# Kernel optimization log

Hardware: AMD Instinct MI355X
Metric: run time of the kernel (lower is better)

The kernel has to match this reference:

```python
"""Hybrid bidirectional encoder trunk: DEPTH parallel-branch residual layers.

Each layer computes
  h = RMSNorm(x)
  [q_lat | kv_lat | k_pe | B | C | u | q_mem | g_attn | g_conv | g_mem | r_attn | r_conv | r_mem] = h @ W_in
  o_attn = MLA(q_lat, kv_lat, k_pe) * silu(g_attn)      (multi-head latent attention, decoupled rotary key, QK-norm)
  o_conv = B * conv3(C * u) * silu(g_conv)               (centred depthwise width-3 short gated convolution)
  o_mem  = XAttn(q_mem, RMSNorm(mem)) * silu(g_mem)     (4-head cross-attention into memory tokens, QK-norm)
  x <- x + W_o( sig(r_attn)*(o_attn W_a) + sig(r_conv)*(o_conv W_c) + sig(r_mem)*(o_mem W_m) )

Inputs : x (BATCH, SEQ, D_MODEL) f32, mem (BATCH, MEM_LEN, D_MODEL) f32,
         positions (BATCH, SEQ) int32, per-layer parameters stacked on a leading DEPTH axis.
Output : (BATCH, SEQ, D_MODEL).
"""
import jax, jax.numpy as jnp
from jax import lax
import numpy as np

D_MODEL = 1024
BATCH = 2
SEQ = 16384
DEPTH = 4

MEM_LEN = 256
N_HEADS_MLA = 8
QK_NOPE_DIM = 64
QK_ROPE_DIM = 32
QK_HEAD_DIM = QK_NOPE_DIM + QK_ROPE_DIM
V_HEAD_DIM = 64
Q_LORA_RANK = 3 * D_MODEL // 8
KV_LORA_RANK = D_MODEL // 4
MLA_WIDTH = N_HEADS_MLA * V_HEAD_DIM
CONV_WIDTH = D_MODEL // 2
CONV_K = 3
N_HEADS_MEM = 4
MEM_HEAD_DIM = 128
MEM_WIDTH = N_HEADS_MEM * MEM_HEAD_DIM

N_BRANCH = 3
ROPE_BASE = 10000.0
Q_BLOCK = 128
EPS = 1e-6

IN_SIZES = (Q_LORA_RANK, KV_LORA_RANK, QK_ROPE_DIM,
            CONV_WIDTH, CONV_WIDTH, CONV_WIDTH,
            MEM_WIDTH,
            MLA_WIDTH, CONV_WIDTH, MEM_WIDTH,
            N_BRANCH * D_MODEL)
IN_WIDTH = sum(IN_SIZES)


def rmsnorm(t, g):
    tf = t.astype(jnp.float32)
    tf = tf * lax.rsqrt(jnp.mean(tf * tf, axis=-1, keepdims=True) + EPS)
    return tf.astype(t.dtype) * g


def split_cols(t, sizes):
    return jnp.split(t, np.cumsum(sizes)[:-1].tolist(), axis=-1)


def rope_tables(positions, dtype):
    inv_freq = ROPE_BASE ** (-jnp.arange(0, QK_ROPE_DIM, 2, dtype=jnp.float32) / QK_ROPE_DIM)
    ang = positions.astype(jnp.float32)[..., None] * inv_freq
    return (jnp.cos(ang)[:, :, None, :].astype(dtype),
            jnp.sin(ang)[:, :, None, :].astype(dtype))


def rope_tail(t, cos, sin):
    t_nope, t1, t2 = split_cols(t, (QK_NOPE_DIM, QK_ROPE_DIM // 2, QK_ROPE_DIM // 2))
    return jnp.concatenate([t_nope, t1 * cos - t2 * sin, t2 * cos + t1 * sin], axis=-1)


def blocked_bidirectional_attention(q, k, v):
    B, S, H, Dh = q.shape
    nblk = S // Q_BLOCK
    qb = q.reshape(B, nblk, Q_BLOCK, H, Dh).transpose(1, 0, 2, 3, 4)
    scale = Dh ** -0.5

    def one_block(q_blk):
        s = jnp.einsum('bqhd,bkhd->bhqk', q_blk, k).astype(jnp.float32) * scale
        p = jax.nn.softmax(s, axis=-1).astype(v.dtype)
        return jnp.einsum('bhqk,bkhd->bqhd', p, v)

    out = lax.map(one_block, qb)
    return out.transpose(1, 0, 2, 3, 4).reshape(B, S, H * v.shape[-1])


def centred_short_conv(z, w, b):
    out = lax.conv_general_dilated(
        z, w[:, None, :], window_strides=(1,),
        padding=((CONV_K // 2, CONV_K // 2),),
        dimension_numbers=('NWC', 'WIO', 'NWC'),
        feature_group_count=z.shape[-1])
    return out + b


def hybrid_layer(x, mem, cos, sin, norm_g, w_in, b_gate, q_norm_g, w_uq, kv_norm_g, w_ukv,
                 q_head_g, k_head_g, conv_w, conv_b, mem_norm_g, w_mkv, mem_q_g, mem_k_g,
                 w_br_attn, w_br_conv, w_br_mem, w_out):
    B, S, _ = x.shape
    M = mem.shape[1]
    h = rmsnorm(x, norm_g)
    proj = h @ w_in
    (q_lat, kv_lat, k_pe, c_b, c_c, c_u, q_mem,
     g_attn, g_conv, g_mem, r) = split_cols(proj, IN_SIZES)

    q = (rmsnorm(q_lat, q_norm_g) @ w_uq).reshape(B, S, N_HEADS_MLA, QK_HEAD_DIM)
    kv = (rmsnorm(kv_lat, kv_norm_g) @ w_ukv).reshape(B, S, N_HEADS_MLA, QK_NOPE_DIM + V_HEAD_DIM)
    k_nope, v = split_cols(kv, (QK_NOPE_DIM, V_HEAD_DIM))
    k_rope = jnp.broadcast_to(k_pe[:, :, None, :], (B, S, N_HEADS_MLA, QK_ROPE_DIM))
    k = jnp.concatenate([k_nope, k_rope], axis=-1)
    q = rope_tail(rmsnorm(q, q_head_g), cos, sin)
    k = rope_tail(rmsnorm(k, k_head_g), cos, sin)
    o_attn = blocked_bidirectional_attention(q, k, v) * jax.nn.silu(g_attn)

    o_conv = c_b * centred_short_conv(c_c * c_u, conv_w, conv_b) * jax.nn.silu(g_conv)

    mkv = (rmsnorm(mem, mem_norm_g) @ w_mkv).reshape(B, M, N_HEADS_MEM, 2 * MEM_HEAD_DIM)
    m_k, m_v = split_cols(mkv, (MEM_HEAD_DIM, MEM_HEAD_DIM))
    mq = rmsnorm(q_mem.reshape(B, S, N_HEADS_MEM, MEM_HEAD_DIM), mem_q_g)
    m_k = rmsnorm(m_k, mem_k_g)
    s = jnp.einsum('bshd,bmhd->bhsm', mq, m_k).astype(jnp.float32) * (MEM_HEAD_DIM ** -0.5)
    p = jax.nn.softmax(s, axis=-1).astype(m_v.dtype)
    o_mem = jnp.einsum('bhsm,bmhd->bshd', p, m_v).reshape(B, S, MEM_WIDTH) * jax.nn.silu(g_mem)

    r_attn, r_conv, r_mem = split_cols(jax.nn.sigmoid(r + b_gate), (D_MODEL, D_MODEL, D_MODEL))
    y = r_attn * (o_attn @ w_br_attn) + r_conv * (o_conv @ w_br_conv) + r_mem * (o_mem @ w_br_mem)
    return x + y @ w_out


def setup_inputs(seed: int = 0) -> dict:
    key = jax.random.key(seed)
    ks = jax.random.split(key, 24)

    def nrm(k, shape, scale):
        return jax.random.normal(k, shape, jnp.float32) * scale

    def gain(k, shape):
        return 1.0 + 0.1 * jax.random.normal(k, shape, jnp.float32)

    x = nrm(ks[0], (BATCH, SEQ, D_MODEL), 1.0)
    mem = nrm(ks[1], (BATCH, MEM_LEN, D_MODEL), 1.0)
    offset = jax.random.randint(ks[2], (BATCH, 1), 0, 1024, dtype=jnp.int32)
    positions = jnp.arange(SEQ, dtype=jnp.int32)[None, :] + offset
    return {
        'x': x,
        'mem': mem,
        'positions': positions,
        'norm_g': gain(ks[3], (DEPTH, D_MODEL)),
        'w_in': nrm(ks[4], (DEPTH, D_MODEL, IN_WIDTH), D_MODEL ** -0.5),
        'b_gate': nrm(ks[5], (DEPTH, N_BRANCH * D_MODEL), 0.1),
        'q_norm_g': gain(ks[6], (DEPTH, Q_LORA_RANK)),
        'w_uq': nrm(ks[7], (DEPTH, Q_LORA_RANK, N_HEADS_MLA * QK_HEAD_DIM), Q_LORA_RANK ** -0.5),
        'kv_norm_g': gain(ks[8], (DEPTH, KV_LORA_RANK)),
        'w_ukv': nrm(ks[9], (DEPTH, KV_LORA_RANK, N_HEADS_MLA * (QK_NOPE_DIM + V_HEAD_DIM)), KV_LORA_RANK ** -0.5),
        'q_head_g': gain(ks[10], (DEPTH, QK_HEAD_DIM)),
        'k_head_g': gain(ks[11], (DEPTH, QK_HEAD_DIM)),
        'conv_w': nrm(ks[12], (DEPTH, CONV_K, CONV_WIDTH), CONV_K ** -0.5),
        'conv_b': nrm(ks[13], (DEPTH, CONV_WIDTH), 0.1),
        'mem_norm_g': gain(ks[14], (DEPTH, D_MODEL)),
        'w_mkv': nrm(ks[15], (DEPTH, D_MODEL, 2 * MEM_WIDTH), D_MODEL ** -0.5),
        'mem_q_g': gain(ks[16], (DEPTH, MEM_HEAD_DIM)),
        'mem_k_g': gain(ks[17], (DEPTH, MEM_HEAD_DIM)),
        'w_br_attn': nrm(ks[18], (DEPTH, MLA_WIDTH, D_MODEL), MLA_WIDTH ** -0.5),
        'w_br_conv': nrm(ks[19], (DEPTH, CONV_WIDTH, D_MODEL), CONV_WIDTH ** -0.5),
        'w_br_mem': nrm(ks[20], (DEPTH, MEM_WIDTH, D_MODEL), MEM_WIDTH ** -0.5),
        'w_out': nrm(ks[21], (DEPTH, D_MODEL, D_MODEL), D_MODEL ** -0.5),
    }


def reference(x, mem, positions, norm_g, w_in, b_gate, q_norm_g, w_uq, kv_norm_g, w_ukv,
              q_head_g, k_head_g, conv_w, conv_b, mem_norm_g, w_mkv, mem_q_g, mem_k_g,
              w_br_attn, w_br_conv, w_br_mem, w_out):
    cos, sin = rope_tables(positions, x.dtype)
    for i in range(DEPTH):
        x = hybrid_layer(x, mem, cos, sin, norm_g[i], w_in[i], b_gate[i], q_norm_g[i], w_uq[i],
                         kv_norm_g[i], w_ukv[i], q_head_g[i], k_head_g[i], conv_w[i], conv_b[i],
                         mem_norm_g[i], w_mkv[i], mem_q_g[i], mem_k_g[i],
                         w_br_attn[i], w_br_conv[i], w_br_mem[i], w_out[i])
    return x
```

## Files before the change

kernel.hip:

```cpp
#include <hip/hip_runtime.h>
#include <hip/hip_cooperative_groups.h>
#include <cstdio>
#include <cstdint>
#include <cmath>
namespace cg = cooperative_groups;

#ifndef EN_MASK
#define EN_MASK 0xFFFF
#endif
#define EN(i) ((EN_MASK >> (i)) & 1)
#ifndef MK_MULTI
#define MK_MULTI 0
#endif

constexpr int DM = 1024, NB = 2, SEQ = 16384, DEPTH = 4, MEML = 256;
constexpr int NH = 8, QLR = 384, KVLR = 256;
constexpr int INW = 7328, PJ = 7424;
constexpr float EPS = 1e-6f;
constexpr int LDS_SCR_OFF = 132224;
constexpr int C_RATTN = 0, C_RCONV = 1024, C_RMEM = 2048, C_GATTN = 3072, C_GCONV = 3584, C_GMEM = 4096, C_CB = 4608, C_CC = 5120, C_CU = 5632,
              C_QMEM = 6144, C_KVLAT = 6656, C_QLAT = 6912, C_KPE = 7296;
constexpr size_t MiB = 1u << 20;
constexpr size_t SZ_WIN = (size_t)PJ * 1024 * 2, SZ_WUQ = 768 * 384 * 2, SZ_WUKV = 1024 * 256 * 2, SZ_WBR = 1024 * 512 * 2, SZ_WOUT = 1024 * 1024 * 2;
constexpr size_t LW_WIN = 0, LW_WUQ = LW_WIN + SZ_WIN, LW_WUKV = LW_WUQ + SZ_WUQ, LW_WBA = LW_WUKV + SZ_WUKV, LW_WBC = LW_WBA + SZ_WBR, LW_WBM = LW_WBC + SZ_WBR,
// ... 11 lines not shown
constexpr size_t WS_QRAW = WS_PROJ + (size_t)SEQ * PJ * 2;
constexpr size_t WS_KVRAW = WS_QRAW + 24 * MiB;
constexpr size_t WS_QF = WS_KVRAW + 32 * MiB;
constexpr size_t WS_KF = WS_QF + 24 * MiB;
constexpr size_t WS_VF = WS_KF + 24 * MiB;
constexpr size_t WS_BAR = WS_VF + 16 * MiB;
constexpr size_t WS_QN = WS_BAR + 16384;
constexpr size_t WS_KQMAX = WS_QN + (size_t)SEQ * 8 * 4;
constexpr size_t WS_END = WS_KQMAX + 256;

typedef unsigned short bf16_t;
typedef short bf16x8 __attribute__((ext_vector_type(8)));
typedef short s16x4 __attribute__((ext_vector_type(4)));
typedef float f32x4 __attribute__((ext_vector_type(4)));
typedef float f32x16 __attribute__((ext_vector_type(16)));
typedef unsigned u32x4 __attribute__((ext_vector_type(4)));
typedef unsigned u32x2 __attribute__((ext_vector_type(2)));
#define LAS __attribute__((address_space(3)))

__device__ __forceinline__ unsigned cvtpk(float lo, float hi) { unsigned r; asm volatile("v_cvt_pk_bf16_f32 %0, %1, %2" : "=v"(r) : "v"(lo), "v"(hi)); return r; }
__device__ __forceinline__ float bflo(unsigned w) { return __uint_as_float(w << 16); }
__device__ __forceinline__ float bfhi(unsigned w) { return __uint_as_float(w & 0xffff0000u); }
__device__ __forceinline__ float bf1(bf16_t h) { return __uint_as_float(((unsigned)h) << 16); }
__device__ __forceinline__ float siluf_(float v) { return v * __builtin_amdgcn_rcpf(1.f + __builtin_amdgcn_exp2f(-1.4426950408889634f * v)); }
__device__ __forceinline__ float sigmoidf_(float v) { return __builtin_amdgcn_rcpf(1.f + __builtin_amdgcn_exp2f(-1.4426950408889634f * v)); }
template <int CTRL> __device__ __forceinline__ float dpp_mov(float v) { return __uint_as_float((unsigned)__builtin_amdgcn_update_dpp(0, (int)__float_as_uint(v), CTRL, 0xF, 0xF, true)); }
__device__ __forceinline__ float sum8(float v) { v += dpp_mov<0xB1>(v); v += dpp_mov<0x4E>(v); v += dpp_mov<0x141>(v); return v; }
__device__ __forceinline__ float sum16(float v) { v = sum8(v); v += dpp_mov<0x140>(v); return v; }
__device__ __forceinline__ float wave_sum(float v) {
    v = sum16(v);
    const float a = __uint_as_float((unsigned)__builtin_amdgcn_readlane((int)__float_as_uint(v), 0)), b = __uint_as_float((unsigned)__builtin_amdgcn_readlane((int)__float_as_uint(v), 16));
    const float c = __uint_as_float((unsigned)__builtin_amdgcn_readlane((int)__float_as_uint(v), 32)), d = __uint_as_float((unsigned)__builtin_amdgcn_readlane((int)__float_as_uint(v), 48));
    return (a + b) + (c + d);
}
__device__ __forceinline__ float sumsq8(u32x4 w) {
    float s = 0.f;
#pragma unroll
    for (int i = 0; i < 4; ++i) { const float a = bflo(w[i]), b = bfhi(w[i]); s += a * a + b * b; }
    return s;
}

namespace pg8 {
constexpr int BM = 256, BK = 64, HALF = 128, HTB = HALF * BK * 2, STAGE_BYTES = 8 * HTB, NXCD = 8, WGM = 4;
__host__ __device__ __forceinline__ int lds_byte(int r, int c) { const int st = (r >> 4) * 2 + (c >> 5), rr = r & 15, cc = c & 31, ob = rr * 64 + cc * 2; return st * 1024 + (ob ^ (((ob >> 9) & 1) << 5)); }
__host__ __device__ __forceinline__ void stage_rc(int b, int& R, int& C) { const int st = b / 1024, sb = b % 1024, swz = sb ^ (((sb >> 9) & 1) << 5); R = (st >> 1) * 16 + swz / 64; C = (st & 1) * 32 + (swz % 64) / 2; }
__host__ __device__ __forceinline__ int perm32(int rho) { const int n = rho >> 4, i = rho & 15; return 8 * (i >> 2) + 4 * n + (i & 3); }
struct Unit { int pm, pn; };
struct Gemm { const bf16_t* A; const bf16_t* Bt; int M, N, K, lda; };
struct StaticOrder {
    int nM, nN, nwg, G, c;
    __device__ void init(int M, int N, int G_, int c_) { nM = M / BM; nN = N / BM; nwg = nM * nN; G = G_; c = c_; }
    __device__ bool next(int i, Unit& u) const {
        const long L = (long)i * G + c; if (L >= nwg) return false;
        int wgid = (int)L; { const int q = nwg / NXCD, r = nwg % NXCD, xcd = wgid % NXCD, off = wgid / NXCD; wgid = (xcd < r ? xcd * (q + 1) : r * (q + 1) + (xcd - r) * q) + off; }
        const int nig = WGM * nN, gid = wgid / nig, fm = gid * WGM, gsz = (nM - fm) < WGM ? (nM - fm) : WGM;
        u.pm = fm + ((wgid % nig) % gsz); u.pn = (wgid % nig) / gsz; return true;
    }
};
struct EpiRT {
    static constexpr bool PERM = true;
    int mode; bf16_t* O; int ldc; const float* rstd; const float* bias; const bf16_t* R; const float* Xin; float* Xout;
    __device__ __forceinline__ void operator()(const f32x4 (&acc)[2][2][4][2], const Unit& u, int wr, int wc, int fr, int fq) const {
        const int row0 = u.pm * BM + wr * 64 + fr, col0 = u.pn * BM + wc * 32 + 8 * fq;
        const int kind = (mode == 1 && u.pn < 12) ? 0 : 2;
        f32x4 bv[2][2];
#pragma unroll
        for (int bj = 0; bj < 2; ++bj) { bv[bj][0] = (f32x4){0.f, 0.f, 0.f, 0.f}; bv[bj][1] = bv[bj][0];
            if (kind == 0) { bv[bj][0] = *(const f32x4*)(bias + col0 + bj * HALF) * -1.4426950408889634f; bv[bj][1] = *(const f32x4*)(bias + col0 + bj * HALF + 4) * -1.4426950408889634f; } }
#pragma unroll
        for (int ai = 0; ai < 2; ++ai)
#pragma unroll
            for (int mp = 0; mp < 2; ++mp) {
                float rs[2]; u32x4 t0[2][2], t1[2][2];
#pragma unroll
                for (int mm = 0; mm < 2; ++mm) { const int row = row0 + ai * HALF + (2 * mp + mm) * 16;
                    rs[mm] = rstd ? rstd[row] : 1.f;
#pragma unroll
                    for (int bj = 0; bj < 2; ++bj) {
                        if (mode == 4) { const size_t off = (size_t)row * 1024 + col0 + bj * HALF; t0[mm][bj] = *(const u32x4*)(Xin + off); t1[mm][bj] = *(const u32x4*)(Xin + off + 4); }
                        else if (mode >= 2) { t0[mm][bj] = *(const u32x4*)(R + (size_t)row * ldc + col0 + bj * HALF);
                            if (mode == 3) t1[mm][bj] = *(const u32x4*)(O + (size_t)row * ldc + col0 + bj * HALF); } } }
#pragma unroll
                for (int mm = 0; mm < 2; ++mm) { const int m = 2 * mp + mm; const int row = row0 + ai * HALF + m * 16;
#pragma unroll
                    for (int bj = 0; bj < 2; ++bj) {
                        f32x4 v0 = acc[ai][bj][m][0], v1 = acc[ai][bj][m][1];
                        if (mode == 4) {
                            const size_t off = (size_t)row * 1024 + col0 + bj * HALF;
                            const u32x4 qa = t0[mm][bj], qb = t1[mm][bj];
                            *(f32x4*)(Xout + off) = (f32x4){__uint_as_float(qa.x), __uint_as_float(qa.y), __uint_as_float(qa.z), __uint_as_float(qa.w)} + v0;
                            *(f32x4*)(Xout + off + 4) = (f32x4){__uint_as_float(qb.x), __uint_as_float(qb.y), __uint_as_float(qb.z), __uint_as_float(qb.w)} + v1;
                        } else {
                            if (kind == 0) {
                                const float nrs = rs[mm] * -1.4426950408889634f;
#pragma unroll
                                for (int e = 0; e < 4; ++e) { v0[e] = __builtin_amdgcn_rcpf(1.f + __builtin_amdgcn_exp2f(fmaf(v0[e], nrs, bv[bj][0][e]))); v1[e] = __builtin_amdgcn_rcpf(1.f + __builtin_amdgcn_exp2f(fmaf(v1[e], nrs, bv[bj][1][e]))); }
                            } else { v0 = v0 * rs[mm]; v1 = v1 * rs[mm]; }
                            bf16_t* op = O + (size_t)row * ldc + col0 + bj * HALF;
                            if (mode == 2 || mode == 3) { const u32x4 q = t0[mm][bj];
                                v0[0] *= bflo(q[0]); v0[1] *= bfhi(q[0]); v0[2] *= bflo(q[1]); v0[3] *= bfhi(q[1]);
                                v1[0] *= bflo(q[2]); v1[1] *= bfhi(q[2]); v1[2] *= bflo(q[3]); v1[3] *= bfhi(q[3]);
                                if (mode == 3) { const u32x4 y = t1[mm][bj];
                                    v0[0] += bflo(y[0]); v0[1] += bfhi(y[0]); v0[2] += bflo(y[1]); v0[3] += bfhi(y[1]);
                                    v1[0] += bflo(y[2]); v1[1] += bfhi(y[2]); v1[2] += bflo(y[3]); v1[3] += bfhi(y[3]); } }
                            u32x4 w; w.x = cvtpk(v0[0], v0[1]); w.y = cvtpk(v0[2], v0[3]); w.z = cvtpk(v1[0], v1[1]); w.w = cvtpk(v1[2], v1[3]);
                            *(u32x4*)op = w;
                        }
                    } }
                asm volatile("" ::: "memory");
            }
    }
};

template <class EpiT>
__device__ __forceinline__ void gemm_phase(LAS unsigned char* lds, const Gemm g, const StaticOrder& S, const EpiT& E, const int tid) {
    const int wid = __builtin_amdgcn_readfirstlane(tid >> 6), lane = tid & 63, wr = wid >> 2, wc = wid & 3, fr = lane & 15, fq = lane >> 4;
    const int K = g.K, nt = K / BK;
    unsigned voffA[2], voffB[2];
#pragma unroll
    for (int i = 0; i < 2; ++i) { int R, C; stage_rc(tid * 16 + i * 8192, R, C); const int Rb = EpiT::PERM ? ((R & ~31) + perm32(R & 31)) : R;
// ... 211 lines not shown
        finishSM(pB0, pB1, alB, l_reg, pa0, pa1, pa2, pa3); SBAR();
        if (SD == 1 || j + 3 < NT) SLOAD(sA, (j + 1 + SD) * KVBLK); SBAR();
        pv_all<DV>(o, vb0 + SHM_V, pa0, pa1, pa2, pa3); PSM(pA0, pA1, mnA, alA);
        __syncthreads(); SWRITE(1, sB);
        RESCX(alA); __syncthreads();
    }
    SBAR(); qkt<DQ>(pB0, pB1, K_lds + SHM_K, qr, r32, hi, negm);
    finishSM(pA0, pA1, alA, l_reg, pa0, pa1, pa2, pa3); SBAR();
    pv_all<DV>(o, vb0, pa0, pa1, pa2, pa3); PSM(pB0, pB1, mnB, alB);
    __syncthreads(); RESCX(alB);
    finishSM(pB0, pB1, alB, l_reg, pa0, pa1, pa2, pa3); SBAR();
    pv_all<DV>(o, vb0 + SHM_V, pa0, pa1, pa2, pa3);
#undef PSM
#undef RESCX
    if (hi == 0) li_l[r32] = l_reg; asm volatile("s_waitcnt lgkmcnt(0)" ::: "memory");
    float rli[16];
#pragma unroll
    for (int r = 0; r < 16; ++r) rli[r] = __builtin_amdgcn_rcpf(li_l[crow(r, hi)]);
    bf16_t* Ow = OG + (size_t)(wid * QBLK) * ldo + r32;
    float gte[NO][16];
#pragma unroll
    for (int r = 0; r < 16; ++r)
#pragma unroll
        for (int d0 = 0; d0 < NO; ++d0) gte[d0][r] = siluf_(bf1(Ow[(size_t)crow(r, hi) * ldo + d0 * 32]));
#pragma unroll
    for (int r = 0; r < 16; ++r)
#pragma unroll
        for (int d0 = 0; d0 < NO; ++d0) Ow[(size_t)crow(r, hi) * ldo + d0 * 32] = (bf16_t)(cvtpk(o[d0][r] * rli[r] * gte[d0][r], 0.f) & 0xffffu);
    __syncthreads();
#undef SLOAD
#undef SWRITE
#undef RESC
}

template <int ldq, int ldo>
__device__ __forceinline__ void attn_fast3(const bf16_t* Qb, const bf16_t* Kh, const bf16_t* Vh, bf16_t* OG, int seq, char* lds, const int tid, const float* qn, float kmax) {
    constexpr int DQ = 96, DV = 64, NQ = DQ / 16, NO = DV / 32, SHM_V = KVBLK * DV * 2, KCH = DQ / 8, VCH = DV / 8;
    const int wid = tid >> 6, lane = tid & 63, r32 = lane & 31, hi = lane >> 5;
    char* K_lds = lds; char* V_lds = lds + 3 * SHM_K;
    float* li_l = (float*)(lds + 3 * SHM_K + 3 * SHM_V) + wid * 64;
    float l_reg = 0; f32x16 o[NO]; bf16x8 qr[NQ];
    const float negm = -(qn[(wid * QBLK + r32) * 8] * kmax);
#pragma unroll
    for (int d = 0; d < NO; ++d) o[d] = f32x16{};
    const bf16_t* Qw = Qb + (size_t)(wid * QBLK + r32) * ldq + hi * 8;
#pragma unroll
    for (int d0 = 0; d0 < NQ; ++d0) qr[d0] = *reinterpret_cast<const bf16x8*>(Qw + d0 * 16);
// ... 22 lines not shown
        STEP3(pA0, pA1, pB0, pB1, sA, sB, j + 1, 1, 2, 0, true, true);
        STEP3(pB0, pB1, pA0, pA1, sB, sA, j + 2, 2, 0, 1, true, true);
        STEP3(pA0, pA1, pB0, pB1, sA, sB, j + 3, 0, 1, 2, true, true);
        STEP3(pB0, pB1, pA0, pA1, sB, sA, j + 4, 1, 2, 0, true, true);
        STEP3(pA0, pA1, pB0, pB1, sA, sB, j + 5, 2, 0, 1, true, true);
    }
    STEP3(pB0, pB1, pA0, pA1, sB, sA, j + 0, 0, 1, 2, true, true);
    STEP3(pA0, pA1, pB0, pB1, sA, sB, j + 1, 1, 2, 0, false, true);
    STEP3(pB0, pB1, pA0, pA1, sB, sA, j + 2, 2, 0, 1, false, false);
    SBAR(); { float al_ = 1.f; finishSM(pB0, pB1, al_, l_reg, pa0, pa1, pa2, pa3); } SBAR();
    pv_all<DV>(o, vb0 + 0 * SHM_V, pa0, pa1, pa2, pa3);
#undef STEP3
#undef SLOAD3
#undef SWRITE3
    if (hi == 0) li_l[r32] = l_reg; asm volatile("s_waitcnt lgkmcnt(0)" ::: "memory");
    float rli[16];
#pragma unroll
    for (int r = 0; r < 16; ++r) rli[r] = __builtin_amdgcn_rcpf(li_l[crow(r, hi)]);
    bf16_t* Ow = OG + (size_t)(wid * QBLK) * ldo + r32;
    float gte[NO][16];
#pragma unroll
    for (int r = 0; r < 16; ++r)
#pragma unroll
        for (int d0 = 0; d0 < NO; ++d0) gte[d0][r] = siluf_(bf1(Ow[(size_t)crow(r, hi) * ldo + d0 * 32]));
#pragma unroll
    for (int r = 0; r < 16; ++r)
#pragma unroll
        for (int d0 = 0; d0 < NO; ++d0) Ow[(size_t)crow(r, hi) * ldo + d0 * 32] = (bf16_t)(cvtpk(o[d0][r] * rli[r] * gte[d0][r], 0.f) & 0xffffu);
    __syncthreads();
}

template <int ldq, int ldo>
__device__ __forceinline__ void attn_dma4(const bf16_t* Qb, const bf16_t* Kh, const bf16_t* Vh, bf16_t* OG, int seq, char* lds, const int tid, const float* qn, float kmax) {
    constexpr int DQ = 96, DV = 64, NQ = DQ / 16, NO = DV / 32, SHM_V = KVBLK * DV * 2;
    const int wid = __builtin_amdgcn_readfirstlane(tid >> 6), lane = tid & 63, r32 = lane & 31, hi = lane >> 5;
    char* K_lds = lds; char* V_lds = lds + 4 * SHM_K;
    LAS unsigned char* Kl = (LAS unsigned char*)lds; LAS unsigned char* Vl = Kl + 4 * SHM_K;
    float* li_l = (float*)(lds + 4 * SHM_K + 4 * SHM_V) + wid * 64;
    float l_reg = 0; f32x16 o[NO]; bf16x8 qr[NQ];
    const float negm = -(qn[(wid * QBLK + r32) * 8] * kmax);
#pragma unroll
    for (int d = 0; d < NO; ++d) o[d] = f32x16{};
    const bf16_t* Qw = Qb + (size_t)(wid * QBLK + r32) * ldq + hi * 8;
#pragma unroll
    for (int d0 = 0; d0 < NQ; ++d0) qr[d0] = *reinterpret_cast<const bf16x8*>(Qw + d0 * 16);
    int kofs0, kofs1, vofs;
    { const int rowa = 4 * wid + (lane >> 4), rowb = rowa + 32, slot = lane & 15;
// ... 22 lines not shown
        if (DOLOAD) BAR_DMA(3); else BAR_DMA(0); } while (0)
    int j = 0;
    for (; j + 4 <= NT - 4; j += 4) {
        STEPD(pB0, pB1, pA0, pA1, j + 0, 0, true); STEPD(pA0, pA1, pB0, pB1, j + 1, 1, true);
        STEPD(pB0, pB1, pA0, pA1, j + 2, 2, true); STEPD(pA0, pA1, pB0, pB1, j + 3, 3, true);
    }
    STEPD(pB0, pB1, pA0, pA1, j + 0, 0, true);
    STEPD(pA0, pA1, pB0, pB1, j + 1, 1, false);
    STEPD(pB0, pB1, pA0, pA1, j + 2, 2, false);
    SBAR(); { float al_ = 1.f; finishSM(pB0, pB1, al_, l_reg, pa0, pa1, pa2, pa3); } SBAR();
    pv_all<DV>(o, vb0 + 3 * SHM_V, pa0, pa1, pa2, pa3);
#undef STEPD
#undef DMA_TILE
#undef BAR_DMA
    if (hi == 0) li_l[r32] = l_reg; asm volatile("s_waitcnt lgkmcnt(0)" ::: "memory");
    float rli[16];
#pragma unroll
    for (int r = 0; r < 16; ++r) rli[r] = __builtin_amdgcn_rcpf(li_l[crow(r, hi)]);
    bf16_t* Ow = OG + (size_t)(wid * QBLK) * ldo + r32;
    float gte[NO][16];
#pragma unroll
    for (int r = 0; r < 16; ++r)
#pragma unroll
        for (int d0 = 0; d0 < NO; ++d0) gte[d0][r] = siluf_(bf1(Ow[(size_t)crow(r, hi) * ldo + d0 * 32]));
#pragma unroll
    for (int r = 0; r < 16; ++r)
#pragma unroll
        for (int d0 = 0; d0 < NO; ++d0) Ow[(size_t)crow(r, hi) * ldo + d0 * 32] = (bf16_t)(cvtpk(o[d0][r] * rli[r] * gte[d0][r], 0.f) & 0xffffu);
    __syncthreads();
}

template <int ldq, int ldo>
__device__ __forceinline__ void attn_mem(const bf16_t* Qb, const bf16_t* Kh, const bf16_t* Vh, bf16_t* OG, char* lds, const int tid) {
    constexpr int DQ = 128, DV = 128, NQ = DQ / 16, NO = DV / 32, SHM_V = KVBLK * DV * 2, NT = 4;
    const int wid = __builtin_amdgcn_readfirstlane(tid >> 6), lane = tid & 63, r32 = lane & 31, hi = lane >> 5;
    char* K_lds = lds; char* V_lds = lds + NT * SHM_K;
    LAS unsigned char* Kl = (LAS unsigned char*)lds; LAS unsigned char* Vl = Kl + NT * SHM_K;
    float* wsf = (float*)(lds + LDS_SCR_OFF) + wid * 64; float* li_l = wsf; float* al_l = wsf + 32;
    int kofs, vofs0, vofs1;
    { const int rowa = 4 * wid + (lane >> 4), slot = lane & 15, fa = (rowa & 7) | (((rowa >> 4) & 1) << 3);
      kofs = rowa * DQ + (slot ^ fa) * 8;
      const int s0 = wid * 64 + lane, s1 = (wid + 8) * 64 + lane;
      { const int sub = s0 >> 5, within = s0 & 31, kk = (sub >> 2) * 8 + (within >> 2), cc = (sub & 3) * 32 + (within & 3) * 8; vofs0 = ((kk & ~0xC) | ((kk & 4) << 1) | ((kk & 8) >> 1)) * DV + cc; }
      { const int sub = s1 >> 5, within = s1 & 31, kk = (sub >> 2) * 8 + (within >> 2), cc = (sub & 3) * 32 + (within & 3) * 8; vofs1 = ((kk & ~0xC) | ((kk & 4) << 1) | ((kk & 8) >> 1)) * DV + cc; } }
    const int vb0 = (int)(uintptr_t)V_lds + v_rd_base(lane);
    asm volatile("s_waitcnt lgkmcnt(0)" ::: "memory"); __builtin_amdgcn_s_barrier(); asm volatile("" ::: "memory");
#pragma unroll
// ... 15 lines not shown
    for (int t = 0; t < NT; ++t) {
        float mn, al;
        qkt<DQ>(p0, p1, K_lds + t * SHM_K, qr, r32, hi, 0.f);
        partialSM<DQ, false>(p0, p1, m_reg, mn, al);
        if (__any(al < 1.f)) { if (hi == 0) al_l[r32] = al; asm volatile("s_waitcnt lgkmcnt(0)" ::: "memory");
#pragma unroll
            for (int d = 0; d < NO; ++d)
#pragma unroll
                for (int r = 0; r < 16; ++r) o[d][r] *= al_l[crow(r, hi)]; }
        finishSM(p0, p1, al, l_reg, pa0, pa1, pa2, pa3); SBAR();
        pv_all<DV>(o, vb0 + t * SHM_V, pa0, pa1, pa2, pa3);
    }
    if (hi == 0) li_l[r32] = l_reg; asm volatile("s_waitcnt lgkmcnt(0)" ::: "memory");
    float rli[16];
#pragma unroll
    for (int r = 0; r < 16; ++r) rli[r] = __builtin_amdgcn_rcpf(li_l[crow(r, hi)]);
    bf16_t* Ow = OG + (size_t)(wid * QBLK) * ldo + r32;
#pragma unroll
    for (int dh = 0; dh < 2; ++dh) {
        float gte[2][16];
#pragma unroll
        for (int r = 0; r < 16; ++r)
#pragma unroll
            for (int d0 = 0; d0 < 2; ++d0) gte[d0][r] = siluf_(bf1(Ow[(size_t)crow(r, hi) * ldo + (2 * dh + d0) * 32]));
#pragma unroll
        for (int r = 0; r < 16; ++r)
#pragma unroll
            for (int d0 = 0; d0 < 2; ++d0) Ow[(size_t)crow(r, hi) * ldo + (2 * dh + d0) * 32] = (bf16_t)(cvtpk(o[2 * dh + d0][r] * rli[r] * gte[d0][r], 0.f) & 0xffffu);
        asm volatile("" ::: "memory"); }
    __syncthreads();
}
}

constexpr int NWAVES = 8;
constexpr int LDS_BYTES = 135168, LDS_CTL_OFF = 132096;

struct Params {
    const float* x; const float* mem; const int* pos;
    const float *norm_g, *w_in, *b_gate, *q_norm_g, *w_uq, *kv_norm_g, *w_ukv, *q_head_g, *k_head_g, *conv_w, *conv_b, *mem_norm_g, *w_mkv, *mem_q_g, *mem_k_g,
                *w_br_attn, *w_br_conv, *w_br_mem, *w_out;
    float* out; unsigned char* ws;
    float inv_freq[16];
};

__device__ __forceinline__ void transpose_item(const float* W, int ldn, int K, const float* gain, bf16_t* WT, int k0, int n0src, int dstrow, LAS float* scr, int lane) {
#pragma unroll
    for (int i = 0; i < 8; ++i) { const int kk = 8 * i + (lane >> 3), c4 = (lane & 7) * 4; const float gn = gain ? gain[k0 + kk] : 1.f;
// ... 75 lines not shown
        unsigned nloc = b.st[0], nx = b.st[1];
        if (nloc == 0u) { xcd_barrier_complete(bar, b.x, nloc, nx); b.st[0] = nloc; b.st[1] = nx; }
        const unsigned old = xb_add(&bar[XB_XSUB(b.x)], 1u);
        const unsigned gen = old / nloc;
        if (old + 1u == (gen + 1u) * nloc) {
            __builtin_amdgcn_fence(__ATOMIC_RELEASE, "agent");
            asm volatile("s_waitcnt vmcnt(0)" ::: "memory");
            const unsigned og = xb_add(&bar[XB_TOP], 1u);
            const unsigned tg = og / nx;
            if (og + 1u == (tg + 1u) * nx) xb_add(&bar[XB_TOPGEN], 1u);
            else XB_SPIN(xb_ld(&bar[XB_TOPGEN]) == tg, bar);
            __builtin_amdgcn_fence(__ATOMIC_ACQUIRE, "agent");
            xb_add(&bar[XB_XGEN(b.x)], 1u);
            asm volatile("s_waitcnt vmcnt(0)" ::: "memory");
        } else {
            XB_SPIN(xb_ld(&bar[XB_XGEN(b.x)]) == gen, bar);
            __builtin_amdgcn_fence(__ATOMIC_ACQUIRE, "agent");
            asm volatile("s_waitcnt vmcnt(0)" ::: "memory");
        }
    }
    __syncthreads();
}

enum { K_S0 = 0, K_S2, K_ROWS, K_CONV, K_QKV, K_MATT, K_ATT, K_G_MKV, K_G_IN, K_G_UQ, K_G_UKV, K_G_BC, K_G_BM, K_G_BA, K_G_OUT };
constexpr int STEPS_PER = 11, N_STEPS = 3 + DEPTH * NB * STEPS_PER;
__host__ __device__ __forceinline__ int step_kind(int s) {
    return s == 0 ? K_G_IN : s == 1 ? K_G_UQ : s == 2 ? K_G_UKV : s == 3 ? K_CONV : s == 4 ? K_QKV : s == 5 ? K_MATT : s == 6 ? K_G_BC : s == 7 ? K_G_BM : s == 8 ? K_ATT : s == 9 ? K_G_BA : K_G_OUT;
}
__host__ __device__ __forceinline__ bool step_sync(int s) { return (0x729 >> s) & 1; }

__global__ void __launch_bounds__(NWAVES * 64, 2) mega(Params p, int lo, int hi) {
    extern __shared__ __attribute__((aligned(16))) unsigned char lds[];
    cg::grid_group grid = cg::this_grid();
    LAS unsigned char* ldsl = (LAS unsigned char*)lds;
    const int G = gridDim.x, bx = blockIdx.x, NGW = G * NWAVES;
    unsigned char* ws = p.ws;
    bf16_t* WMKV = (bf16_t*)(ws + WS_WMKV); bf16_t* MEMB = (bf16_t*)(ws + WS_MEMB); bf16_t* MKVRAW = (bf16_t*)(ws + WS_MKVRAW);
    bf16_t* MK = (bf16_t*)(ws + WS_MK); bf16_t* MV = (bf16_t*)(ws + WS_MV); float* MRSTD = (float*)(ws + WS_MRSTD); float* RSTD = (float*)(ws + WS_RSTD);
    bf16_t* XB = (bf16_t*)(ws + WS_XB); bf16_t* PROJ = (bf16_t*)(ws + WS_PROJ); bf16_t* QRAW = (bf16_t*)(ws + WS_QRAW); bf16_t* KVRAW = (bf16_t*)(ws + WS_KVRAW);
    float* QN = (float*)(ws + WS_QN); float* KQMAX = (float*)(ws + WS_KQMAX);
    bf16_t* QF = (bf16_t*)(ws + WS_QF); bf16_t* KF = (bf16_t*)(ws + WS_KF); bf16_t* VF = (bf16_t*)(ws + WS_VF);
    if (threadIdx.x < 4) ((volatile LAS unsigned*)(ldsl + LDS_CTL_OFF))[threadIdx.x] = 0u;
    __syncthreads();
    const XcdBarrier xbar = xcd_barrier_post((unsigned*)(ws + WS_BAR), (volatile LAS unsigned*)(ldsl + LDS_CTL_OFF));
    for (int st = lo; st < hi; ++st) {
        int tidv = threadIdx.x; asm volatile("" : "+v"(tidv));
        const int tid = tidv, lane = tid & 63, wave = __builtin_amdgcn_readfirstlane(tid >> 6), gw = bx * NWAVES + wave;
        int kind, l = 0, b = 0; bool sync_after = true;
        if (st < 3) kind = (st == 0) ? K_S0 : (st == 1 ? K_G_MKV : K_S2);
        else { const int r = st - 3, i = r / STEPS_PER, sidx = r % STEPS_PER; l = i >> 1; b = i & 1; kind = step_kind(sidx); sync_after = step_sync(sidx); }
        unsigned char* lw = ws + WS_LW + (size_t)l * LW_SIZE;
        const float* xin = (l == 0 ? p.x : (const float*)p.out) + (size_t)b * SEQ * 1024;
        float* xout = p.out + (size_t)b * SEQ * 1024;

#ifndef NO_GEMM
        if (kind >= K_G_MKV) {
            pg8::Gemm g; pg8::EpiRT E; E.mode = 0; E.O = nullptr; E.ldc = PJ; E.rstd = nullptr; E.bias = nullptr; E.R = nullptr; E.Xin = nullptr; E.Xout = nullptr;
            g.M = SEQ; g.N = 1024; g.K = 512; g.lda = PJ;
            if (kind == K_G_MKV)      { g.A = MEMB; g.Bt = WMKV; g.M = NB * MEML; g.N = DEPTH * 1024; g.K = 1024; g.lda = 1024; E.O = MKVRAW; E.ldc = DEPTH * 1024; E.rstd = MRSTD; }
            else if (kind == K_G_IN)  { g.A = XB; g.Bt = (const bf16_t*)(lw + LW_WIN); g.N = PJ; g.K = 1024; g.lda = 1024; E.mode = 1; E.O = PROJ; E.rstd = RSTD; E.bias = p.b_gate + l * 3072; }
            else if (kind == K_G_UQ)  { g.A = PROJ + C_QLAT; g.Bt = (const bf16_t*)(lw + LW_WUQ); g.N = 768; g.K = 384; E.O = QRAW; E.ldc = 768; }
            else if (kind == K_G_UKV) { g.A = PROJ + C_KVLAT; g.Bt = (const bf16_t*)(lw + LW_WUKV); g.N = 1024; g.K = 256; E.O = KVRAW; E.ldc = 1024; }
            else if (kind == K_G_BC)  { g.A = PROJ + C_CB; g.Bt = (const bf16_t*)(lw + LW_WBC); E.mode = 2; E.O = PROJ + C_RCONV; E.R = PROJ + C_RCONV; }
            else if (kind == K_G_BM)  { g.A = PROJ + C_GMEM; g.Bt = (const bf16_t*)(lw + LW_WBM); E.mode = 3; E.O = PROJ + C_RCONV; E.R = PROJ + C_RMEM; }
            else if (kind == K_G_BA)  { g.A = PROJ + C_GATTN; g.Bt = (const bf16_t*)(lw + LW_WBA); E.mode = 3; E.O = PROJ + C_RCONV; E.R = PROJ + C_RATTN; }
            else                      { g.A = PROJ + C_RCONV; g.Bt = (const bf16_t*)(lw + LW_WOUT); g.K = 1024; E.mode = 4; E.Xin = xin; E.Xout = xout; }
            pg8::StaticOrder S; S.init(g.M, g.N, G, bx);
            pg8::gemm_phase(ldsl, g, S, E, tid);
            if (kind == K_G_BA && (l * 2 + b) + 1 < DEPTH * NB) {
                const int ln = (l * 2 + b + 1) >> 1, bn = (l * 2 + b + 1) & 1;
                const float* xn = (ln == 0 ? p.x : (const float*)p.out) + (size_t)bn * SEQ * 1024;
                __syncthreads();
                rows_to_bf16(xn, XB, RSTD, SEQ, gw, NGW, lane);
                if (bx == 0 && tid < 16) KQMAX[tid] = 0.f;
            }
        }
#endif
#ifndef ONLY_GEMM
        if (kind == K_S0) {
            LAS float* scr = (LAS float*)(ldsl + wave * 16384);
            constexpr int I_IN = 16 * (INW / 32), I_UQ = 6 * 24, I_UKV = 4 * 32, I_MKV = 16 * 32, I_BR = 8 * 32, I_OUT = 16 * 32;
            constexpr int I_L = I_IN + I_UQ + I_UKV + I_MKV + 3 * I_BR + I_OUT;
            for (int it = gw; it < DEPTH * I_L; it += NGW) {
                const int ll = it / I_L; int r = it % I_L;
                unsigned char* lwl = ws + WS_LW + (size_t)ll * LW_SIZE;
                const float* src; const float* gain = nullptr; bf16_t* dst; int ldn, K, kb, nb, drow;
                if (r < I_IN) { const int nblk = INW / 32; kb = r / nblk; nb = r % nblk; src = p.w_in + (size_t)ll * 1024 * INW; ldn = INW; K = 1024; gain = p.norm_g + ll * 1024; dst = (bf16_t*)(lwl + LW_WIN); drow = win_dst_col(32 * nb); }
                else if ((r -= I_IN) < I_UQ) { kb = r / 24; nb = r % 24; src = p.w_uq + (size_t)ll * 384 * 768; ldn = 768; K = 384; gain = p.q_norm_g + ll * 384; dst = (bf16_t*)(lwl + LW_WUQ); drow = 32 * nb; }
                else if ((r -= I_UQ) < I_UKV) { kb = r / 32; nb = r % 32; src = p.w_ukv + (size_t)ll * 256 * 1024; ldn = 1024; K = 256; gain = p.kv_norm_g + ll * 256; dst = (bf16_t*)(lwl + LW_WUKV); drow = 32 * nb; }
// ... 27 lines not shown
        } else if (kind == K_ROWS) {
            rows_to_bf16(xin, XB, RSTD, SEQ, gw, NGW, lane);
            if (bx == 0 && tid < 16) KQMAX[tid] = 0.f;
        } else if (kind == K_CONV) {
            const float* cw = p.conv_w + l * 3 * 512; const float* cbv = p.conv_b + l * 512; const float* mqg = p.mem_q_g + l * 128;
            const int c0 = lane * 8;
            const f32x4 w0a = *(const f32x4*)(cw + c0), w0b = *(const f32x4*)(cw + c0 + 4), w1a = *(const f32x4*)(cw + 512 + c0), w1b = *(const f32x4*)(cw + 512 + c0 + 4);
            const f32x4 w2a = *(const f32x4*)(cw + 1024 + c0), w2b = *(const f32x4*)(cw + 1024 + c0 + 4), bia = *(const f32x4*)(cbv + c0), bib = *(const f32x4*)(cbv + c0 + 4);
            const f32x4 gqa = *(const f32x4*)(mqg + (lane & 15) * 8), gqb = *(const f32x4*)(mqg + (lane & 15) * 8 + 4);
            const float W0[8] = {w0a.x, w0a.y, w0a.z, w0a.w, w0b.x, w0b.y, w0b.z, w0b.w}, W1[8] = {w1a.x, w1a.y, w1a.z, w1a.w, w1b.x, w1b.y, w1b.z, w1b.w};
            const float W2[8] = {w2a.x, w2a.y, w2a.z, w2a.w, w2b.x, w2b.y, w2b.z, w2b.w}, BI[8] = {bia.x, bia.y, bia.z, bia.w, bib.x, bib.y, bib.z, bib.w};
            const float gq[8] = {gqa.x, gqa.y, gqa.z, gqa.w, gqb.x, gqb.y, gqb.z, gqb.w};
            for (int t = gw; t < SEQ; t += NGW) {
                bf16_t* pr = PROJ + (size_t)t * PJ;
                const u32x4 z4 = (u32x4){0u, 0u, 0u, 0u};
                const u32x4 cc0 = *(const u32x4*)(pr + C_CC + c0), cu0 = *(const u32x4*)(pr + C_CU + c0);
                const u32x4 ccm = t > 0 ? *(const u32x4*)(pr - PJ + C_CC + c0) : z4, cum = t > 0 ? *(const u32x4*)(pr - PJ + C_CU + c0) : z4;
                const u32x4 ccp = t < SEQ - 1 ? *(const u32x4*)(pr + PJ + C_CC + c0) : z4, cup = t < SEQ - 1 ? *(const u32x4*)(pr + PJ + C_CU + c0) : z4;
                const u32x4 cb = *(const u32x4*)(pr + C_CB + c0), gc = *(const u32x4*)(pr + C_GCONV + c0);
                const u32x4 qm = *(const u32x4*)(pr + C_QMEM + c0);
                u32x4 oc;
#pragma unroll
                for (int i = 0; i < 4; ++i) {
                    const float lo_ = bflo(cb[i]) * (W0[2 * i] * bflo(ccm[i]) * bflo(cum[i]) + W1[2 * i] * bflo(cc0[i]) * bflo(cu0[i]) + W2[2 * i] * bflo(ccp[i]) * bflo(cup[i]) + BI[2 * i]) * siluf_(bflo(gc[i]));
                    const float hi_ = bfhi(cb[i]) * (W0[2 * i + 1] * bfhi(ccm[i]) * bfhi(cum[i]) + W1[2 * i + 1] * bfhi(cc0[i]) * bfhi(cu0[i]) + W2[2 * i + 1] * bfhi(ccp[i]) * bfhi(cup[i]) + BI[2 * i + 1]) * siluf_(bfhi(gc[i]));
                    oc[i] = cvtpk(lo_, hi_);
                }
                *(u32x4*)(pr + C_CB + c0) = oc;
                float ss = sumsq8(qm); ss = sum16(ss);
                const float rs = rsqrtf(ss * (1.f / 128.f) + EPS);
                u32x4 oq; oq.x = cvtpk(bflo(qm.x) * rs * gq[0], bfhi(qm.x) * rs * gq[1]); oq.y = cvtpk(bflo(qm.y) * rs * gq[2], bfhi(qm.y) * rs * gq[3]);
                oq.z = cvtpk(bflo(qm.z) * rs * gq[4], bfhi(qm.z) * rs * gq[5]); oq.w = cvtpk(bflo(qm.w) * rs * gq[6], bfhi(qm.w) * rs * gq[7]);
                *(u32x4*)(pr + C_QMEM + c0) = oq;
            }
        } else if (kind == K_QKV) {
            const float* qg = p.q_head_g + l * 96; const float* kg = p.k_head_g + l * 96;
            const int h = lane >> 3, j = lane & 7;
            const float if0 = p.inv_freq[2 * j], if1 = p.inv_freq[2 * j + 1];
            const f32x4 qga = *(const f32x4*)(qg + 8 * j), qgb = *(const f32x4*)(qg + 8 * j + 4), kga = *(const f32x4*)(kg + 8 * j), kgb = *(const f32x4*)(kg + 8 * j + 4);
            const float QG[8] = {qga.x, qga.y, qga.z, qga.w, qgb.x, qgb.y, qgb.z, qgb.w}, KG[8] = {kga.x, kga.y, kga.z, kga.w, kgb.x, kgb.y, kgb.z, kgb.w};
            const float qr0 = qg[64 + 2 * j], qr1 = qg[65 + 2 * j], qr2 = qg[80 + 2 * j], qr3 = qg[81 + 2 * j];
            const float kr0 = kg[64 + 2 * j], kr1 = kg[65 + 2 * j], kr2 = kg[80 + 2 * j], kr3 = kg[81 + 2 * j];
            constexpr float CQ = 0.10206207261596575f * 1.4426950408889634f;
            float qmax2 = 0.f, kmax2 = 0.f;
            for (int t = gw; t < SEQ; t += NGW) {
                const bf16_t* pr = PROJ + (size_t)t * PJ;
                float sq = 0.f, skv = 0.f;
                if (lane < 48) sq = sumsq8(*(const u32x4*)(pr + C_QLAT + lane * 8));
// ... 125 lines not shown
```

Before: 10.73 ms.

## Fuse SiLU gates into input-GEMM epilogue and defer output GEMM into next iteration

The input-projection epilogue now applies SiLU to the three gate column blocks, so the attention, cross-attention and conv consumers read pre-activated gates instead of recomputing SiLU per element. Branch outputs are accumulated into a separate KVRAW buffer rather than in place in PROJ columns, using a new residual stride. The step schedule is rotated so each layer's W_o GEMM runs at the start of the next iteration, with one extra final step and a reduced barrier mask. This aims to cut redundant transcendental work and grid barriers, but relies on KVRAW being free at those points and on the reordered dependencies staying correct.

Measured after the change: 10.68 ms. About the same (-0.5%).

```diff
diff --git a/kernel.hip b/kernel.hip
--- a/kernel.hip
+++ b/kernel.hip
@@ -57,7 +57,6 @@
 __device__ __forceinline__ float bflo(unsigned w) { return __uint_as_float(w << 16); }
 __device__ __forceinline__ float bfhi(unsigned w) { return __uint_as_float(w & 0xffff0000u); }
 __device__ __forceinline__ float bf1(bf16_t h) { return __uint_as_float(((unsigned)h) << 16); }
-__device__ __forceinline__ float siluf_(float v) { return v * __builtin_amdgcn_rcpf(1.f + __builtin_amdgcn_exp2f(-1.4426950408889634f * v)); }
 __device__ __forceinline__ float sigmoidf_(float v) { return __builtin_amdgcn_rcpf(1.f + __builtin_amdgcn_exp2f(-1.4426950408889634f * v)); }
 template <int CTRL> __device__ __forceinline__ float dpp_mov(float v) { return __uint_as_float((unsigned)__builtin_amdgcn_update_dpp(0, (int)__float_as_uint(v), CTRL, 0xF, 0xF, true)); }
 __device__ __forceinline__ float sum8(float v) { v += dpp_mov<0xB1>(v); v += dpp_mov<0x4E>(v); v += dpp_mov<0x141>(v); return v; }
@@ -94,14 +93,14 @@
 };
 struct EpiRT {
     static constexpr bool PERM = true;
-    int mode; bf16_t* O; int ldc; const float* rstd; const float* bias; const bf16_t* R; const float* Xin; float* Xout;
+    int mode; bf16_t* O; int ldc; const float* rstd; const float* bias; const bf16_t* R; const float* Xin; float* Xout; int ldr;
     __device__ __forceinline__ void operator()(const f32x4 (&acc)[2][2][4][2], const Unit& u, int wr, int wc, int fr, int fq) const {
         const int row0 = u.pm * BM + wr * 64 + fr, col0 = u.pn * BM + wc * 32 + 8 * fq;
-        const int kind = (mode == 1 && u.pn < 12) ? 0 : 2;
+        const int kind = (mode == 1) ? (u.pn < 12 ? 0 : (u.pn < 18 ? 1 : 2)) : 2;
         f32x4 bv[2][2];
 #pragma unroll
         for (int bj = 0; bj < 2; ++bj) { bv[bj][0] = (f32x4){0.f, 0.f, 0.f, 0.f}; bv[bj][1] = bv[bj][0];
-            if (kind == 0) { bv[bj][0] = *(const f32x4*)(bias + col0 + bj * HALF) * -1.4426950408889634f; bv[bj][1] = *(const f32x4*)(bias + col0 + bj * HALF + 4) * -1.4426950408889634f; } }
+            if (kind == 0) { bv[bj][0] = *(const f32x4*)(bias + col0 + bj * HALF); bv[bj][1] = *(const f32x4*)(bias + col0 + bj * HALF + 4); } }
 #pragma unroll
         for (int ai = 0; ai < 2; ++ai)
 #pragma unroll
@@ -113,7 +112,7 @@
 #pragma unroll
                     for (int bj = 0; bj < 2; ++bj) {
                         if (mode == 4) { const size_t off = (size_t)row * 1024 + col0 + bj * HALF; t0[mm][bj] = *(const u32x4*)(Xin + off); t1[mm][bj] = *(const u32x4*)(Xin + off + 4); }
-                        else if (mode >= 2) { t0[mm][bj] = *(const u32x4*)(R + (size_t)row * ldc + col0 + bj * HALF);
+                        else if (mode >= 2) { t0[mm][bj] = *(const u32x4*)(R + (size_t)row * ldr + col0 + bj * HALF);
                             if (mode == 3) t1[mm][bj] = *(const u32x4*)(O + (size_t)row * ldc + col0 + bj * HALF); } } }
 #pragma unroll
                 for (int mm = 0; mm < 2; ++mm) { const int m = 2 * mp + mm; const int row = row0 + ai * HALF + m * 16;
@@ -126,11 +125,15 @@
                             *(f32x4*)(Xout + off) = (f32x4){__uint_as_float(qa.x), __uint_as_float(qa.y), __uint_as_float(qa.z), __uint_as_float(qa.w)} + v0;
                             *(f32x4*)(Xout + off + 4) = (f32x4){__uint_as_float(qb.x), __uint_as_float(qb.y), __uint_as_float(qb.z), __uint_as_float(qb.w)} + v1;
                         } else {
+                            v0 = v0 * rs[mm]; v1 = v1 * rs[mm];
                             if (kind == 0) {
-                                const float nrs = rs[mm] * -1.4426950408889634f;
-#pragma unroll
-                                for (int e = 0; e < 4; ++e) { v0[e] = __builtin_amdgcn_rcpf(1.f + __builtin_amdgcn_exp2f(fmaf(v0[e], nrs, bv[bj][0][e]))); v1[e] = __builtin_amdgcn_rcpf(1.f + __builtin_amdgcn_exp2f(fmaf(v1[e], nrs, bv[bj][1][e]))); }
-                            } else { v0 = v0 * rs[mm]; v1 = v1 * rs[mm]; }
+                                v0 = v0 + bv[bj][0]; v1 = v1 + bv[bj][1];
+#pragma unroll
+                                for (int e = 0; e < 4; ++e) { v0[e] = sigmoidf_(v0[e]); v1[e] = sigmoidf_(v1[e]); }
+                            } else if (kind == 1) {
+#pragma unroll
+                                for (int e = 0; e < 4; ++e) { v0[e] = v0[e] * sigmoidf_(v0[e]); v1[e] = v1[e] * sigmoidf_(v1[e]); }
+                            }
                             bf16_t* op = O + (size_t)row * ldc + col0 + bj * HALF;
                             if (mode == 2 || mode == 3) { const u32x4 q = t0[mm][bj];
                                 v0[0] *= bflo(q[0]); v0[1] *= bfhi(q[0]); v0[2] *= bflo(q[1]); v0[3] *= bfhi(q[1]);
@@ -388,7 +391,7 @@
 #pragma unroll
     for (int r = 0; r < 16; ++r)
 #pragma unroll
-        for (int d0 = 0; d0 < NO; ++d0) gte[d0][r] = siluf_(bf1(Ow[(size_t)crow(r, hi) * ldo + d0 * 32]));
+        for (int d0 = 0; d0 < NO; ++d0) gte[d0][r] = bf1(Ow[(size_t)crow(r, hi) * ldo + d0 * 32]);
 #pragma unroll
     for (int r = 0; r < 16; ++r)
 #pragma unroll
@@ -457,7 +460,7 @@
 #pragma unroll
     for (int r = 0; r < 16; ++r)
 #pragma unroll
-        for (int d0 = 0; d0 < NO; ++d0) gte[d0][r] = siluf_(bf1(Ow[(size_t)crow(r, hi) * ldo + d0 * 32]));
+        for (int d0 = 0; d0 < NO; ++d0) gte[d0][r] = bf1(Ow[(size_t)crow(r, hi) * ldo + d0 * 32]);
 #pragma unroll
     for (int r = 0; r < 16; ++r)
 #pragma unroll
@@ -526,7 +529,7 @@
 #pragma unroll
     for (int r = 0; r < 16; ++r)
 #pragma unroll
-        for (int d0 = 0; d0 < NO; ++d0) gte[d0][r] = siluf_(bf1(Ow[(size_t)crow(r, hi) * ldo + d0 * 32]));
+        for (int d0 = 0; d0 < NO; ++d0) gte[d0][r] = bf1(Ow[(size_t)crow(r, hi) * ldo + d0 * 32]);
 #pragma unroll
     for (int r = 0; r < 16; ++r)
 #pragma unroll
@@ -588,7 +591,7 @@
 #pragma unroll
         for (int r = 0; r < 16; ++r)
 #pragma unroll
-            for (int d0 = 0; d0 < 2; ++d0) gte[d0][r] = siluf_(bf1(Ow[(size_t)crow(r, hi) * ldo + (2 * dh + d0) * 32]));
+            for (int d0 = 0; d0 < 2; ++d0) gte[d0][r] = bf1(Ow[(size_t)crow(r, hi) * ldo + (2 * dh + d0) * 32]);
 #pragma unroll
         for (int r = 0; r < 16; ++r)
 #pragma unroll
@@ -710,12 +713,12 @@
     __syncthreads();
 }
 
-enum { K_S0 = 0, K_S2, K_ROWS, K_CONV, K_QKV, K_MATT, K_ATT, K_G_MKV, K_G_IN, K_G_UQ, K_G_UKV, K_G_BC, K_G_BM, K_G_BA, K_G_OUT };
-constexpr int STEPS_PER = 11, N_STEPS = 3 + DEPTH * NB * STEPS_PER;
+enum { K_S0 = 0, K_S2, K_ROWS, K_CONV, K_QKV, K_MATT, K_ATT, K_NOP, K_G_MKV, K_G_IN, K_G_UQ, K_G_UKV, K_G_BC, K_G_BM, K_G_BA, K_G_OUT };
+constexpr int STEPS_PER = 11, N_ITERS = DEPTH * NB, N_STEPS = 3 + N_ITERS * STEPS_PER + 1;
 __host__ __device__ __forceinline__ int step_kind(int s) {
-    return s == 0 ? K_G_IN : s == 1 ? K_G_UQ : s == 2 ? K_G_UKV : s == 3 ? K_CONV : s == 4 ? K_QKV : s == 5 ? K_MATT : s == 6 ? K_G_BC : s == 7 ? K_G_BM : s == 8 ? K_ATT : s == 9 ? K_G_BA : K_G_OUT;
-}
-__host__ __device__ __forceinline__ bool step_sync(int s) { return (0x729 >> s) & 1; }
+    return s == 0 ? K_G_OUT : s == 1 ? K_G_IN : s == 2 ? K_G_UQ : s == 3 ? K_G_UKV : s == 4 ? K_CONV : s == 5 ? K_QKV : s == 6 ? K_MATT : s == 7 ? K_G_BC : s == 8 ? K_G_BM : s == 9 ? K_ATT : K_G_BA;
+}
+__host__ __device__ __forceinline__ bool step_sync(int s) { return (0x652 >> s) & 1; }
 
 __global__ void __launch_bounds__(NWAVES * 64, 2) mega(Params p, int lo, int hi) {
     extern __shared__ __attribute__((aligned(16))) unsigned char lds[];
@@ -736,23 +739,28 @@
         const int tid = tidv, lane = tid & 63, wave = __builtin_amdgcn_readfirstlane(tid >> 6), gw = bx * NWAVES + wave;
         int kind, l = 0, b = 0; bool sync_after = true;
         if (st < 3) kind = (st == 0) ? K_S0 : (st == 1 ? K_G_MKV : K_S2);
-        else { const int r = st - 3, i = r / STEPS_PER, sidx = r % STEPS_PER; l = i >> 1; b = i & 1; kind = step_kind(sidx); sync_after = step_sync(sidx); }
+        else { const int r = st - 3; int it;
+            if (r == N_ITERS * STEPS_PER) { kind = K_G_OUT; it = N_ITERS - 1; }
+            else { it = r / STEPS_PER; const int sidx = r % STEPS_PER; kind = step_kind(sidx); sync_after = step_sync(sidx);
+                   if (sidx == 0) { if (it == 0) kind = K_NOP; else it -= 1; } }
+            l = it >> 1; b = it & 1; }
         unsigned char* lw = ws + WS_LW + (size_t)l * LW_SIZE;
         const float* xin = (l == 0 ? p.x : (const float*)p.out) + (size_t)b * SEQ * 1024;
         float* xout = p.out + (size_t)b * SEQ * 1024;
 
 #ifndef NO_GEMM
         if (kind >= K_G_MKV) {
-            pg8::Gemm g; pg8::EpiRT E; E.mode = 0; E.O = nullptr; E.ldc = PJ; E.rstd = nullptr; E.bias = nullptr; E.R = nullptr; E.Xin = nullptr; E.Xout = nullptr;
+            bf16_t* YB = KVRAW;
+            pg8::Gemm g; pg8::EpiRT E; E.ldr = PJ; E.mode = 0; E.O = nullptr; E.ldc = PJ; E.rstd = nullptr; E.bias = nullptr; E.R = nullptr; E.Xin = nullptr; E.Xout = nullptr;
             g.M = SEQ; g.N = 1024; g.K = 512; g.lda = PJ;
             if (kind == K_G_MKV)      { g.A = MEMB; g.Bt = WMKV; g.M = NB * MEML; g.N = DEPTH * 1024; g.K = 1024; g.lda = 1024; E.O = MKVRAW; E.ldc = DEPTH * 1024; E.rstd = MRSTD; }
             else if (kind == K_G_IN)  { g.A = XB; g.Bt = (const bf16_t*)(lw + LW_WIN); g.N = PJ; g.K = 1024; g.lda = 1024; E.mode = 1; E.O = PROJ; E.rstd = RSTD; E.bias = p.b_gate + l * 3072; }
             else if (kind == K_G_UQ)  { g.A = PROJ + C_QLAT; g.Bt = (const bf16_t*)(lw + LW_WUQ); g.N = 768; g.K = 384; E.O = QRAW; E.ldc = 768; }
             else if (kind == K_G_UKV) { g.A = PROJ + C_KVLAT; g.Bt = (const bf16_t*)(lw + LW_WUKV); g.N = 1024; g.K = 256; E.O = KVRAW; E.ldc = 1024; }
-            else if (kind == K_G_BC)  { g.A = PROJ + C_CB; g.Bt = (const bf16_t*)(lw + LW_WBC); E.mode = 2; E.O = PROJ + C_RCONV; E.R = PROJ + C_RCONV; }
-            else if (kind == K_G_BM)  { g.A = PROJ + C_GMEM; g.Bt = (const bf16_t*)(lw + LW_WBM); E.mode = 3; E.O = PROJ + C_RCONV; E.R = PROJ + C_RMEM; }
-            else if (kind == K_G_BA)  { g.A = PROJ + C_GATTN; g.Bt = (const bf16_t*)(lw + LW_WBA); E.mode = 3; E.O = PROJ + C_RCONV; E.R = PROJ + C_RATTN; }
-            else                      { g.A = PROJ + C_RCONV; g.Bt = (const bf16_t*)(lw + LW_WOUT); g.K = 1024; E.mode = 4; E.Xin = xin; E.Xout = xout; }
+            else if (kind == K_G_BC)  { g.A = PROJ + C_CB; g.Bt = (const bf16_t*)(lw + LW_WBC); E.mode = 2; E.O = YB; E.ldc = 1024; E.R = PROJ + C_RCONV; }
+            else if (kind == K_G_BM)  { g.A = PROJ + C_GMEM; g.Bt = (const bf16_t*)(lw + LW_WBM); E.mode = 3; E.O = YB; E.ldc = 1024; E.R = PROJ + C_RMEM; }
+            else if (kind == K_G_BA)  { g.A = PROJ + C_GATTN; g.Bt = (const bf16_t*)(lw + LW_WBA); E.mode = 3; E.O = YB; E.ldc = 1024; E.R = PROJ + C_RATTN; }
+            else                      { g.A = YB; g.lda = 1024; g.Bt = (const bf16_t*)(lw + LW_WOUT); g.K = 1024; E.mode = 4; E.Xin = xin; E.Xout = xout; }
             pg8::StaticOrder S; S.init(g.M, g.N, G, bx);
             pg8::gemm_phase(ldsl, g, S, E, tid);
             if (kind == K_G_BA && (l * 2 + b) + 1 < DEPTH * NB) {
@@ -826,8 +834,8 @@
                 u32x4 oc;
 #pragma unroll
                 for (int i = 0; i < 4; ++i) {
-                    const float lo_ = bflo(cb[i]) * (W0[2 * i] * bflo(ccm[i]) * bflo(cum[i]) + W1[2 * i] * bflo(cc0[i]) * bflo(cu0[i]) + W2[2 * i] * bflo(ccp[i]) * bflo(cup[i]) + BI[2 * i]) * siluf_(bflo(gc[i]));
-                    const float hi_ = bfhi(cb[i]) * (W0[2 * i + 1] * bfhi(ccm[i]) * bfhi(cum[i]) + W1[2 * i + 1] * bfhi(cc0[i]) * bfhi(cu0[i]) + W2[2 * i + 1] * bfhi(ccp[i]) * bfhi(cup[i]) + BI[2 * i + 1]) * siluf_(bfhi(gc[i]));
+                    const float lo_ = bflo(cb[i]) * (W0[2 * i] * bflo(ccm[i]) * bflo(cum[i]) + W1[2 * i] * bflo(cc0[i]) * bflo(cu0[i]) + W2[2 * i] * bflo(ccp[i]) * bflo(cup[i]) + BI[2 * i]) * bflo(gc[i]);
+                    const float hi_ = bfhi(cb[i]) * (W0[2 * i + 1] * bfhi(ccm[i]) * bfhi(cum[i]) + W1[2 * i + 1] * bfhi(cc0[i]) * bfhi(cu0[i]) + W2[2 * i + 1] * bfhi(ccp[i]) * bfhi(cup[i]) + BI[2 * i + 1]) * bfhi(gc[i]);
                     oc[i] = cvtpk(lo_, hi_);
                 }
                 *(u32x4*)(pr + C_CB + c0) = oc;
```
